# Optimization experiments

Hardware: AMD Instinct MI355X
Metric: run time of the kernel (lower is better)

Reference implementation:

```python
"""Hybrid decoder trunk: 4 layers of a parallel-branch hybrid block (Griffin-style gated merge).

Per layer (pre-RMSNorm everywhere, plain residual adds):
  x += 0.5 * SwiGLU_1(rms(x))                                  (macaron half-step FFN, before mixing)
  h  = rms(x); one combined input projection h @ W_in -> columns split among
       [RG-LRU x-branch | RG-LRU gelu gate branch | q | k | v | forget-gate logits | merge gates A,B]
       branch A: causal depthwise conv(4) -> RG-LRU (associative scan) -> * gelu(gate) -> D_MODEL
       branch B: forgetting attention (QK-RMSNorm, cumulative log-forget bias, no RoPE),
                 swept in 128-query blocks -> D_MODEL
       merged = sigmoid(gA) * yA + sigmoid(gB) * yB ;  x += merged @ W_o
  x += 0.5 * SwiGLU_2(rms(x))                                  (macaron half-step FFN, after mixing)
  x += sigmoid(rms(x) @ W_pg + b_pg) * (p[i] @ W_pe)           (per-layer input embedding)
final RMSNorm.

Inputs:  x (BATCH, SEQ, D_MODEL) f32, p (DEPTH, BATCH, SEQ, PLE_DIM) f32, per-layer weights stacked on DEPTH.
Output:  (BATCH, SEQ, D_MODEL).
"""
import math
import jax, jax.numpy as jnp
from jax import lax
import numpy as np

D_MODEL = 1024
BATCH = 4
SEQ = 8192
DEPTH = 4

PLE_DIM = 256
D_FF = 2816
D_RNN = D_MODEL
RNN_BLOCKS = 16
RNN_BW = D_RNN // RNN_BLOCKS
CONV_W = 4
RG_C = 8.0
N_HEADS = 8
HEAD_DIM = 128
D_ATTN = N_HEADS * HEAD_DIM
Q_BLOCK = 128
N_IN = 2 * D_RNN + 3 * D_ATTN + N_HEADS + 2 * D_MODEL
EPS = 1e-6


def rms_norm(x, g):
    xf = x.astype(jnp.float32)
    y = xf * lax.rsqrt(jnp.mean(xf * xf, axis=-1, keepdims=True) + EPS)
    return (y * g.astype(jnp.float32)).astype(x.dtype)


def swiglu_ffn(h, w_in, w_out):
    g, u = jnp.split(h @ w_in, 2, axis=-1)
    return (jax.nn.silu(g) * u) @ w_out


def causal_dwconv(x, w, b):
    S = x.shape[1]
    xp = jnp.pad(x, ((0, 0), (CONV_W - 1, 0), (0, 0)))
    y = b + xp[:, 0:S] * w[0]
    for k in range(1, CONV_W):
        y = y + xp[:, k:k + S] * w[k]
    return y


def rg_lru(x, w_a, b_a, w_x, b_x, lam):
    B, S, C = x.shape
    xb = x.reshape(B, S, RNN_BLOCKS, RNN_BW)
    r = jax.nn.sigmoid(jnp.einsum('bsnc,ncd->bsnd', xb, w_a).reshape(B, S, C) + b_a)
    i = jax.nn.sigmoid(jnp.einsum('bsnc,ncd->bsnd', xb, w_x).reshape(B, S, C) + b_x)
    log_a = -RG_C * r.astype(jnp.float32) * jax.nn.softplus(-lam.astype(jnp.float32))
    a = jnp.exp(log_a)
    mult = jnp.sqrt(-jnp.expm1(2.0 * log_a))
    u = mult * (i * x).astype(jnp.float32)

    def combine(left, right):
        a1, b1 = left
        a2, b2 = right
        return a1 * a2, a2 * b1 + b2

    _, h = lax.associative_scan(combine, (a, u), axis=1)
    return h.astype(x.dtype)


def forgetting_attention(q, k, v, f_logit, f_b, q_g, k_g):
    B, S, _ = q.shape
    q = rms_norm(q.reshape(B, S, N_HEADS, HEAD_DIM), q_g)
    k = rms_norm(k.reshape(B, S, N_HEADS, HEAD_DIM), k_g)
    v = v.reshape(B, S, N_HEADS, HEAD_DIM)
    log_f = jax.nn.log_sigmoid((f_logit + f_b).astype(jnp.float32))
    dcum = jnp.cumsum(log_f, axis=1).transpose(0, 2, 1)
    qh = q.transpose(0, 2, 1, 3)
    kh = k.transpose(0, 2, 1, 3)
    vh = v.transpose(0, 2, 1, 3)
    nb = S // Q_BLOCK
    q_blocks = qh.reshape(B, N_HEADS, nb, Q_BLOCK, HEAD_DIM).transpose(2, 0, 1, 3, 4)
    d_blocks = dcum.reshape(B, N_HEADS, nb, Q_BLOCK).transpose(2, 0, 1, 3)
    kpos = jnp.arange(S)
    scale = 1.0 / math.sqrt(HEAD_DIM)

    def one_block(args):
        qb, dqb, blk = args
        s = jnp.einsum('bhqd,bhkd->bhqk', qb, kh).astype(jnp.float32) * scale
        s = s + dqb[..., None] - dcum[:, :, None, :]
        qpos = blk * Q_BLOCK + jnp.arange(Q_BLOCK)
        s = jnp.where(kpos[None, :] <= qpos[:, None], s, -jnp.inf)
        pr = jax.nn.softmax(s, axis=-1).astype(vh.dtype)
        return jnp.einsum('bhqk,bhkd->bhqd', pr, vh)

    o = lax.map(one_block, (q_blocks, d_blocks, jnp.arange(nb)))
    return o.transpose(1, 0, 3, 2, 4).reshape(B, S, D_ATTN)


def setup_inputs(seed: int = 0) -> dict:
    key = jax.random.key(seed)
    ks = jax.random.split(key, 32)
    f32 = jnp.float32

    def nrm(k, shape, fan_in):
        return jax.random.normal(k, shape, f32) * (fan_in ** -0.5)

    def gain(k, shape):
        return 1.0 + 0.05 * jax.random.normal(k, shape, f32)

    def small(k, shape):
        return 0.02 * jax.random.normal(k, shape, f32)

    a_c = jax.random.uniform(ks[12], (DEPTH, D_RNN), f32, 0.9, 0.999)
    s = a_c ** (1.0 / RG_C)
    rg_lambda = jnp.log(s) - jnp.log1p(-s)

    return {
        "x": jax.random.normal(ks[0], (BATCH, SEQ, D_MODEL), f32),
        "p": jax.random.normal(ks[1], (DEPTH, BATCH, SEQ, PLE_DIM), f32),
        "ffn1_norm": gain(ks[2], (DEPTH, D_MODEL)),
        "ffn1_w_in": nrm(ks[3], (DEPTH, D_MODEL, 2 * D_FF), D_MODEL),
        "ffn1_w_out": nrm(ks[4], (DEPTH, D_FF, D_MODEL), D_FF),
        "mix_norm": gain(ks[5], (DEPTH, D_MODEL)),
        "w_in": nrm(ks[6], (DEPTH, D_MODEL, N_IN), D_MODEL),
        "merge_b": small(ks[7], (DEPTH, 2 * D_MODEL)),
        "conv_w": nrm(ks[8], (DEPTH, CONV_W, D_RNN), CONV_W),
        "conv_b": small(ks[9], (DEPTH, D_RNN)),
        "rg_wa": nrm(ks[10], (DEPTH, RNN_BLOCKS, RNN_BW, RNN_BW), RNN_BW),
        "rg_ba": small(ks[11], (DEPTH, D_RNN)),
        "rg_wx": nrm(ks[13], (DEPTH, RNN_BLOCKS, RNN_BW, RNN_BW), RNN_BW),
        "rg_bx": small(ks[14], (DEPTH, D_RNN)),
        "rg_lambda": rg_lambda,
        "f_b": jax.random.uniform(ks[15], (DEPTH, N_HEADS), f32, 1.0, 4.0),
        "q_norm": gain(ks[16], (DEPTH, HEAD_DIM)),
        "k_norm": gain(ks[17], (DEPTH, HEAD_DIM)),
        "w_rnn_out": nrm(ks[18], (DEPTH, D_RNN, D_MODEL), D_RNN),
        "w_attn_out": nrm(ks[19], (DEPTH, D_ATTN, D_MODEL), D_ATTN),
        "w_o": nrm(ks[20], (DEPTH, D_MODEL, D_MODEL), D_MODEL),
        "ffn2_norm": gain(ks[21], (DEPTH, D_MODEL)),
        "ffn2_w_in": nrm(ks[22], (DEPTH, D_MODEL, 2 * D_FF), D_MODEL),
        "ffn2_w_out": nrm(ks[23], (DEPTH, D_FF, D_MODEL), D_FF),
        "ple_norm": gain(ks[24], (DEPTH, D_MODEL)),
        "ple_w_gate": nrm(ks[25], (DEPTH, D_MODEL, D_MODEL), D_MODEL),
        "ple_b_gate": small(ks[26], (DEPTH, D_MODEL)),
        "ple_w_proj": nrm(ks[27], (DEPTH, PLE_DIM, D_MODEL), PLE_DIM),
        "final_norm": gain(ks[28], (D_MODEL,)),
    }


def reference(x, p, ffn1_norm, ffn1_w_in, ffn1_w_out, mix_norm, w_in, merge_b,
              conv_w, conv_b, rg_wa, rg_ba, rg_wx, rg_bx, rg_lambda, f_b, q_norm, k_norm,
              w_rnn_out, w_attn_out, w_o, ffn2_norm, ffn2_w_in, ffn2_w_out,
              ple_norm, ple_w_gate, ple_b_gate, ple_w_proj, final_norm):
    split_idx = list(np.cumsum([D_RNN, D_RNN, D_ATTN, D_ATTN, D_ATTN, N_HEADS, D_MODEL]))
    for i in range(DEPTH):
        x = x + 0.5 * swiglu_ffn(rms_norm(x, ffn1_norm[i]), ffn1_w_in[i], ffn1_w_out[i])

        h = rms_norm(x, mix_norm[i])
        proj = h @ w_in[i]
        rx, rgate, q, k, v, f_logit, ga, gb = jnp.split(proj, split_idx, axis=-1)

        rx = causal_dwconv(rx, conv_w[i], conv_b[i])
        ya = rg_lru(rx, rg_wa[i], rg_ba[i], rg_wx[i], rg_bx[i], rg_lambda[i])
        ya = (ya * jax.nn.gelu(rgate)) @ w_rnn_out[i]

        yb = forgetting_attention(q, k, v, f_logit, f_b[i], q_norm[i], k_norm[i]) @ w_attn_out[i]

        mb_a, mb_b = jnp.split(merge_b[i], 2)
        merged = jax.nn.sigmoid(ga + mb_a) * ya + jax.nn.sigmoid(gb + mb_b) * yb
        x = x + merged @ w_o[i]

        x = x + 0.5 * swiglu_ffn(rms_norm(x, ffn2_norm[i]), ffn2_w_in[i], ffn2_w_out[i])

        gate = jax.nn.sigmoid(rms_norm(x, ple_norm[i]) @ ple_w_gate[i] + ple_b_gate[i])
        x = x + gate * (p[i] @ ple_w_proj[i])
    return rms_norm(x, final_norm)
```

## Files before the change

### kernel.hip

```cpp
#include <hip/hip_runtime.h>
#include <hip/hip_cooperative_groups.h>
#include <hip/hip_bf16.h>
#include <cstdio>
#include <cstdint>
namespace cg = cooperative_groups;

#ifndef PROBE
#define PROBE 0
#endif
#define LAS __attribute__((address_space(3)))
typedef unsigned short bf16_t;
typedef short bf16x8 __attribute__((ext_vector_type(8)));
typedef short s16x4 __attribute__((ext_vector_type(4)));
typedef float f32x4 __attribute__((ext_vector_type(4)));
typedef float f32x16 __attribute__((ext_vector_type(16)));
typedef unsigned u32x4 __attribute__((ext_vector_type(4)));
typedef unsigned u32x2 __attribute__((ext_vector_type(2)));

constexpr int NB = 4, SEQ = 8192, T = NB * SEQ, DM = 1024, FF = 2816, NH = 8, HD = 128, NL = 4, PLE = 256, NIN = 7176;
constexpr float EPS = 1e-6f;
constexpr float LOG2E = 1.4426950408889634f;

constexpr size_t MiB = 1u << 20;
constexpr size_t WS_SS0 = 0, WS_SS1 = 2 * MiB, WS_LOGF = 4 * MiB, WS_ND2 = 5 * MiB, WS_AGG = 6 * MiB, WS_VEC = 8 * MiB;
// ... 562 lines not shown
        int Ln = slot[it & 1]; Ln = __builtin_amdgcn_readfirstlane(Ln);
        const bool last = Ln >= total;
        const BlockRef nxt = last ? cur : mk_ref(Ln, C, Q, K, V, O, ND);
        if (!last && tid == 0) slot[(it + 1) & 1] = (int)atomicAdd(ctr, 1u);
        attn_block(cur, nxt, lds, S);
        if (last) break;
        cur = nxt;
    }
}
#undef KSWZ
#undef SBAR
}


#define XB_TMO      128
#define XB_XCNT(j)  (256  + 64 * (j))
#define XB_XSUB(j)  (1280 + 64 * (j))
#define XB_XGEN(j)  (2304 + 64 * (j))
#define XB_TOP      3328
#define XB_TOPGEN   3392
#define XCD_BAR_WORDS 3456
#define XB_SPIN_CAP (1u << 22)
constexpr size_t WS_BAR = WS_VEC + 524288;
constexpr int LDS_BARST = LDS_BYTES - 64;
__device__ __forceinline__ unsigned xb_ld(unsigned* p)              { return __hip_atomic_load(p, __ATOMIC_RELAXED, __HIP_MEMORY_SCOPE_AGENT); }
__device__ __forceinline__ unsigned xb_add(unsigned* p, unsigned v) { return __hip_atomic_fetch_add(p, v, __ATOMIC_RELAXED, __HIP_MEMORY_SCOPE_AGENT); }
__device__ __forceinline__ unsigned xb_xcc_id() { return (unsigned)__builtin_amdgcn_s_getreg((3 << 11) | 20) & 0xFu; }
#define XB_SPIN(cond, bar) do { unsigned _sp = 0; while (cond) { __builtin_amdgcn_s_sleep(1); \
    if ((++_sp & 255u) == 0u) { if (xb_ld(&(bar)[XB_TMO])) break; if (_sp > XB_SPIN_CAP) { atomicAdd(&(bar)[XB_TMO], 1u); break; } } } } while (0)
__device__ __forceinline__ void xcd_barrier_complete(unsigned* bar, unsigned x, unsigned& nloc, unsigned& nx) {
    const unsigned G = gridDim.x * gridDim.y * gridDim.z;
    unsigned sum, cnt, mine, sp = 0u;
    for (;;) {
        sum = 0u; cnt = 0u; mine = 0u;
#pragma unroll
        for (unsigned j = 0; j < 16; ++j) { const unsigned c = xb_ld(&bar[XB_XCNT(j)]); sum += c; cnt += (c > 0u) ? 1u : 0u; mine = (j == x) ? c : mine; }
        if (sum == G) break;
        __builtin_amdgcn_s_sleep(1);
        if ((++sp & 255u) == 0u) { if (xb_ld(&bar[XB_TMO])) break; if (sp > XB_SPIN_CAP) { atomicAdd(&bar[XB_TMO], 1u); break; } }
    }
    nloc = mine > 0u ? mine : 1u; nx = cnt > 0u ? cnt : 1u;
}
__device__ __forceinline__ void xcd_barrier(unsigned* bar, volatile LAS unsigned* st) {
    asm volatile("s_waitcnt vmcnt(0)" ::: "memory");
    __syncthreads();
    if (threadIdx.x == 0) {
        const unsigned x = xb_xcc_id();
        __builtin_amdgcn_s_waitcnt(0);
        unsigned nloc = st[0], nx = st[1];
        if (nloc == 0u) { xcd_barrier_complete(bar, x, nloc, nx); st[0] = nloc; st[1] = nx; }
        const unsigned old = xb_add(&bar[XB_XSUB(x)], 1u);
        const unsigned gen = old / nloc;
        if (old + 1u == (gen + 1u) * nloc) {
            __builtin_amdgcn_fence(__ATOMIC_RELEASE, "agent");
            asm volatile("s_waitcnt vmcnt(0)" ::: "memory");
            const unsigned og = xb_add(&bar[XB_TOP], 1u);
            const unsigned tg = og / nx;
            if (og + 1u == (tg + 1u) * nx) xb_add(&bar[XB_TOPGEN], 1u);
            else XB_SPIN(xb_ld(&bar[XB_TOPGEN]) == tg, bar);
            __builtin_amdgcn_fence(__ATOMIC_ACQUIRE, "agent");
            xb_add(&bar[XB_XGEN(x)], 1u);
            asm volatile("s_waitcnt vmcnt(0)" ::: "memory");
        } else {
            XB_SPIN(xb_ld(&bar[XB_XGEN(x)]) == gen, bar);
            __builtin_amdgcn_fence(__ATOMIC_ACQUIRE, "agent");
            asm volatile("s_waitcnt vmcnt(0)" ::: "memory");
        }
    }
    __syncthreads();
}
#ifndef PHMASK
#define PHMASK 0xffff
#endif
#ifndef PROBE
#define PROBE 0
#endif
__device__ __forceinline__ int opaque_i(int v) { asm volatile("" : "+s"(v)); return v; }
#define REP(n) for (int rep_ = 0, nrep_ = ((PROBE == (n)) ? opaque_i(2) : 1); rep_ < nrep_; ++rep_)
#define PH(n) ((PHMASK >> (n)) & 1)
struct Params { const float* in[29]; float* out; unsigned char* ws; };
enum { I_X = 0, I_P, I_F1N, I_F1IN, I_F1OUT, I_MIXN, I_WIN, I_MERGEB, I_CONVW, I_CONVB, I_RGWA, I_RGBA, I_RGWX, I_RGBX, I_RGLAM, I_FB, I_QN, I_KN,
       I_WRNN, I_WATT, I_WO, I_F2N, I_F2IN, I_F2OUT, I_PLEN, I_PLEWG, I_PLEBG, I_PLEWP, I_FINALN };

__device__ __forceinline__ float wave_sum(float v) {
#pragma unroll
    for (int o = 1; o < 64; o <<= 1) v += __shfl_xor(v, o);
    return v;
}
__device__ __forceinline__ void tr_item(const float* W, int ldw, int scol, const float* gain, float wscale, bf16_t* WT, int K, int drow, int k0, LAS float* scr, int lane) {
#pragma unroll
    for (int i = 0; i < 32; ++i) { const int kk = 2 * i + (lane >> 5); float v = W[(size_t)(k0 + kk) * ldw + scol + (lane & 31)]; if (gain) v *= gain[k0 + kk]; scr[kk * 33 + (lane & 31)] = v * wscale; }
    LDS_WAIT(); asm volatile("" ::: "memory");
    const int c = lane & 7;
#pragma unroll
    for (int j = 0; j < 4; ++j) { const int n = (lane >> 3) + 8 * j; const LAS float* s = scr + (8 * c) * 33 + n;
        u32x4 o; o.x = cvtpk(s[0 * 33], s[1 * 33]); o.y = cvtpk(s[2 * 33], s[3 * 33]); o.z = cvtpk(s[4 * 33], s[5 * 33]); o.w = cvtpk(s[6 * 33], s[7 * 33]);
        *(u32x4*)(WT + (size_t)(drow + n) * K + k0 + 8 * c) = o; }
    LDS_WAIT(); asm volatile("" ::: "memory");
}
__device__ __forceinline__ bool tr_seg(int& it, const float* W, int ldw, const float* gain, float wscale, bf16_t* WT, int K, int nrows, int mode, LAS float* scr, int lane) {
    const int nblk = nrows / 32, nit = (K / 64) * nblk;
    if (it >= nit) { it -= nit; return false; }
    const int kb = it / nblk, d0 = (it % nblk) * 32; int scol = d0;
    if (mode == 1) { const int t = d0 >> 8, r = d0 & 255; scol = (r >> 7) * FF + t * 128 + (r & 127); }
    else if (mode == 2) { scol = d0 < 5120 ? d0 : d0 + 8; }
    tr_item(W, ldw, scol, gain, wscale, WT, K, d0, kb * 64, scr, lane);
    return true;
}

#define GRID_SYNC() REP(3) do { xcd_barrier((unsigned*)(P.ws + WS_BAR), (volatile LAS unsigned*)(lds + LDS_BARST)); } while (0)
#define PHASE_IDS_ int tid = threadIdx.x; asm volatile("" : "+v"(tid)); const int lane = tid & 63, wave = __builtin_amdgcn_readfirstlane(tid >> 6), gw = vcu * 8 + wave, gt = bx * 512 + tid; (void)lane; (void)gw; (void)gt;
#define ssA ((float*)(ws + WS_SS0))
#define ssB ((float*)(ws + WS_SS1))
#define logf_ ((float*)(ws + WS_LOGF))
#define nd2 ((float*)(ws + WS_ND2))
#define agg ((float*)(ws + WS_AGG))
#define sp8 ((float*)(ws + WS_VEC))
#define wfg ((float*)(ws + WS_VEC) + 4096)
#define W1in_t ((bf16_t*)(ws + WS_W1IN))
#define W1out_t ((bf16_t*)(ws + WS_W1OUT))
#define Win_t ((bf16_t*)(ws + WS_WIN))
#define Wg_t ((bf16_t*)(ws + WS_WG))
#define Wr_t ((bf16_t*)(ws + WS_WR))
#define Wat_t ((bf16_t*)(ws + WS_WAT))
#define Wo_t ((bf16_t*)(ws + WS_WO))
#define W2in_t ((bf16_t*)(ws + WS_W2IN))
#define W2out_t ((bf16_t*)(ws + WS_W2OUT))
#define Wpg_t ((bf16_t*)(ws + WS_WPG))
#define Wpe_t ((bf16_t*)(ws + WS_WPE))
#define xb ((bf16_t*)(ws + WS_XB))
#define pb ((bf16_t*)(ws + WS_PB))
#define R ((bf16_t*)(ws + WS_R))
#define X1 ((bf16_t*)(ws + WS_X1))
#define act R
#define b_rx R
#define b_rgate (R + (size_t)T * DM)
#define b_q (R + 2 * (size_t)T * DM)
#define b_k (R + 3 * (size_t)T * DM)
#define b_v (R + 4 * (size_t)T * DM)
#define b_ga (R + 5 * (size_t)T * DM)
#define b_gb (R + 6 * (size_t)T * DM)
#define xb2 b_k
#define b_rxc xb
#define b_L b_rx
#define b_U X1
#define b_ya xb
#define b_mrg X1
#define b_E X1
#define xres (P.out + zz)
#define IN(i) (P.in[(i) + zz])
#define PHASE_PTRS int zz; asm volatile("s_mov_b32 %0, 0" : "=s"(zz)); unsigned char* ws = P.ws + zz; int G = G0, bx = bx0, vcu = vcu0; asm volatile("" : "+s"(G), "+s"(bx), "+s"(vcu)); const int NGW = G * 8, NGT = G * 512; (void)NGW; (void)NGT; (void)ws;


template <int l> __device__ __forceinline__ void layer_body(const Params& P, LAS unsigned char* lds, unsigned char* lds_raw, cg::grid_group& grid, const int G0, const int bx0, const int vcu0) {
    pg8::StaticOrder SO;
#if PH(0)
        REP(1) {
            PHASE_PTRS PHASE_IDS_
            LAS float* scr = (LAS float*)(lds + wave * 16384);
            const float* f1n = IN(I_F1N) + l * DM; const float* mixn = IN(I_MIXN) + l * DM; const float* f2n = IN(I_F2N) + l * DM; const float* plen = IN(I_PLEN) + l * DM;
            const float* f1in = IN(I_F1IN) + (size_t)l * DM * 2 * FF; const float* f1out = IN(I_F1OUT) + (size_t)l * FF * DM;
            const float* win = IN(I_WIN) + (size_t)l * DM * NIN;
            const float* wrnn = IN(I_WRNN) + (size_t)l * DM * DM; const float* watt = IN(I_WATT) + (size_t)l * DM * DM; const float* wo = IN(I_WO) + (size_t)l * DM * DM;
            const float* f2in = IN(I_F2IN) + (size_t)l * DM * 2 * FF; const float* f2out = IN(I_F2OUT) + (size_t)l * FF * DM;
            const float* plewg = IN(I_PLEWG) + (size_t)l * DM * DM; const float* plewp = IN(I_PLEWP) + (size_t)l * PLE * DM;
            constexpr int NIT = 16 * 176 + 44 * 32 + 16 * 224 + 3 * 16 * 32 + 16 * 176 + 44 * 32 + 16 * 32 + 4 * 32;
            for (int it0 = gw; it0 < NIT; it0 += NGW) {
                int it = it0;
                if (tr_seg(it, f1in, 2 * FF, f1n, 1.f, W1in_t, DM, 2 * FF, 1, scr, lane)) continue;
                if (tr_seg(it, f1out, DM, nullptr, 0.5f, W1out_t, FF, DM, 0, scr, lane)) continue;
                if (tr_seg(it, win, NIN, mixn, 1.f, Win_t, DM, 7 * DM, 2, scr, lane)) continue;
                if (tr_seg(it, wrnn, DM, nullptr, 1.f, Wr_t, DM, DM, 0, scr, lane)) continue;
                if (tr_seg(it, watt, DM, nullptr, 1.f, Wat_t, DM, DM, 0, scr, lane)) continue;
                if (tr_seg(it, wo, DM, nullptr, 1.f, Wo_t, DM, DM, 0, scr, lane)) continue;
                if (tr_seg(it, f2in, 2 * FF, f2n, 1.f, W2in_t, DM, 2 * FF, 1, scr, lane)) continue;
                if (tr_seg(it, f2out, DM, nullptr, 0.5f, W2out_t, FF, DM, 0, scr, lane)) continue;
                if (tr_seg(it, plewg, DM, plen, 1.f, Wpg_t, DM, DM, 0, scr, lane)) continue;
                tr_seg(it, plewp, DM, nullptr, 1.f, Wpe_t, PLE, DM, 0, scr, lane);
            }
            const float* rgwa = IN(I_RGWA) + (size_t)l * 16 * 64 * 64; const float* rgwx = IN(I_RGWX) + (size_t)l * 16 * 64 * 64;
            for (int e = gt; e < 2048 * 128; e += NGT) {
                const int Rr = e >> 7, kk = e & 127, pn = Rr >> 8, j = Rr & 255, c = 128 * pn + (j & 127), ic = 128 * pn + kk, blk = c >> 6;
                float v = 0.f; if ((ic >> 6) == blk) v = ((j >> 7) ? rgwx : rgwa)[((size_t)blk * 64 + (ic & 63)) * 64 + (c & 63)];
                Wg_t[e] = (bf16_t)(cvtpk(v, 0.f) & 0xffffu);
            }
            const float* lam = IN(I_RGLAM) + l * DM;
            for (int e = gt; e < DM; e += NGT) sp8[e] = 8.f * log1pf(expf(-lam[e]));
            for (int e = gt; e < DM * 8; e += NGT) { const int k = e >> 3, h = e & 7; wfg[e] = mixn[k] * win[(size_t)k * NIN + 5120 + h]; }
            const float* pl = IN(I_P) + (size_t)l * T * PLE;
            for (int e0 = gt; e0 < T * PLE / 8; e0 += 4 * NGT) { f32x4 pa[4], pq[4];
#pragma unroll
                for (int k = 0; k < 4; ++k) { const int e = e0 + k * NGT; if (e < T * PLE / 8) { pa[k] = *(const f32x4*)(pl + (size_t)e * 8); pq[k] = *(const f32x4*)(pl + (size_t)e * 8 + 4); } }
#pragma unroll
                for (int k = 0; k < 4; ++k) { const int e = e0 + k * NGT; if (e < T * PLE / 8) { u32x4 w; w.x = cvtpk(pa[k][0], pa[k][1]); w.y = cvtpk(pa[k][2], pa[k][3]); w.z = cvtpk(pq[k][0], pq[k][1]); w.w = cvtpk(pq[k][2], pq[k][3]); *(u32x4*)(pb + (size_t)e * 8) = w; } } }
            if (l == 0) {
                const float* x0 = IN(I_X);
                for (int row = gw; row < T; row += NGW) {
                    const f32x4* xr = (const f32x4*)(x0 + (size_t)row * DM) + lane; float s = 0.f;
                    u32x2* o8 = (u32x2*)(xb2 + (size_t)row * DM) + lane;
#pragma unroll
                    for (int j = 0; j < 4; ++j) { const f32x4 v = xr[64 * j]; s += (v[0] * v[0] + v[1] * v[1]) + (v[2] * v[2] + v[3] * v[3]); u32x2 w; w.x = cvtpk(v[0], v[1]); w.y = cvtpk(v[2], v[3]); o8[64 * j] = w; }
                    s = wave_sum(s);
                    if (lane < 16) ssA[(size_t)row * 16 + lane] = lane == 0 ? s : 0.f;
                }
            }
        }
#endif
        GRID_SYNC();
#if PH(1)
        REP(2) { PHASE_PTRS pg8::Gemm g{xb2, W1in_t, T, 2 * FF, DM, DM, 0}; SO.init(T, 2 * FF, G, bx); pg8::EpiSwiGLU E{act, ssA};
          pg8::gemm_phase<pg8::EpiSwiGLU, true>(lds, g, SO, E); }
#endif
        GRID_SYNC();
#if PH(2)
#if PROBE == 8
        { PHASE_PTRS const float* xin0 = (l == 0) ? IN(I_X) : xres; pg8::Gemm g{act, W1out_t, T, DM, FF, FF, 0}; SO.init(T, DM, G, bx);
          pg8::EpiResid<false> E{xin0, (float*)(R + 2 * (size_t)T * DM * 2), R + 6 * (size_t)T * DM, agg, nullptr, nullptr, nullptr};
          pg8::gemm_phase<pg8::EpiResid<false>, true>(lds, g, SO, E); }
#endif
        { PHASE_PTRS const float* xin0 = (l == 0) ? IN(I_X) : xres; pg8::Gemm g{act, W1out_t, T, DM, FF, FF, 0}; SO.init(T, DM, G, bx); pg8::EpiResid<false> E{xin0, xres, xb, ssB, nullptr, nullptr, nullptr};
          pg8::gemm_phase<pg8::EpiResid<false>, true>(lds, g, SO, E); }
#endif
        GRID_SYNC();
#if PH(3)
        REP(6) { PHASE_PTRS pg8::Gemm g{xb, Win_t, T, 7 * DM, DM, DM, 0}; SO.init(T, 7 * DM, G, bx); pg8::EpiProj E{R, ssB, IN(I_QN) + l * HD, IN(I_KN) + l * HD, (LAS float*)(lds + 131072)};
          pg8::gemm_phase<pg8::EpiProj, true>(lds, g, SO, E); }
        REP(1) {
            PHASE_PTRS PHASE_IDS_
            LAS float* wl = (LAS float*)lds;
            __syncthreads();
            for (int e = tid; e < DM * 8; e += 512) wl[e] = wfg[e];
            __syncthreads();
            const float* fb = IN(I_FB) + l * NH;
            f32x4 wr0[16], wr1[16];
#pragma unroll
            for (int j = 0; j < 4; ++j)
#pragma unroll
                for (int e = 0; e < 4; ++e) { const int k = 256 * j + 4 * lane + e; wr0[j * 4 + e] = *(const LAS f32x4*)(wl + k * 8); wr1[j * 4 + e] = *(const LAS f32x4*)(wl + k * 8 + 4); }
            f32x4 xv[4];
            if (gw < T) { const f32x4* xr0 = (const f32x4*)(xres + (size_t)gw * DM) + lane;
#pragma unroll
                for (int j = 0; j < 4; ++j) xv[j] = xr0[64 * j]; }
            for (int row = gw; row < T; row += NGW) {
                float s = 0.f; float a8[8] = {0.f, 0.f, 0.f, 0.f, 0.f, 0.f, 0.f, 0.f};
                f32x4 xc4[4];
#pragma unroll
                for (int j = 0; j < 4; ++j) xc4[j] = xv[j];
                if (row + NGW < T) { const f32x4* xrn = (const f32x4*)(xres + (size_t)(row + NGW) * DM) + lane;
#pragma unroll
                    for (int j = 0; j < 4; ++j) xv[j] = xrn[64 * j]; }
#pragma unroll
                for (int j = 0; j < 4; ++j) { const f32x4 v = xc4[j]; s += (v[0] * v[0] + v[1] * v[1]) + (v[2] * v[2] + v[3] * v[3]);
#pragma unroll
                    for (int e = 0; e < 4; ++e) { const f32x4 w0 = wr0[j * 4 + e], w1 = wr1[j * 4 + e];
                        a8[0] += v[e] * w0[0]; a8[1] += v[e] * w0[1]; a8[2] += v[e] * w0[2]; a8[3] += v[e] * w0[3]; a8[4] += v[e] * w1[0]; a8[5] += v[e] * w1[1]; a8[6] += v[e] * w1[2]; a8[7] += v[e] * w1[3]; } }
                s = wave_sum(s); const float r = rsqrtf(s * (1.f / DM) + EPS);
                float b4[4], c2[2], mine;
                { const bool up = lane & 1;
#pragma unroll
                  for (int i = 0; i < 4; ++i) { const float snd = up ? a8[i] : a8[4 + i], kp = up ? a8[4 + i] : a8[i]; b4[i] = kp + __shfl_xor(snd, 1); } }
                { const bool up = lane & 2;
#pragma unroll
                  for (int i = 0; i < 2; ++i) { const float snd = up ? b4[i] : b4[2 + i], kp = up ? b4[2 + i] : b4[i]; c2[i] = kp + __shfl_xor(snd, 2); } }
                { const bool up = lane & 4; const float snd = up ? c2[0] : c2[1], kp = up ? c2[1] : c2[0]; mine = kp + __shfl_xor(snd, 4); }
                mine += __shfl_xor(mine, 8); mine += __shfl_xor(mine, 16); mine += __shfl_xor(mine, 32);
                if (lane < 8) { const int hh = ((lane & 1) << 2) | (lane & 2) | ((lane >> 2) & 1);
                    const float z = mine * r + fb[hh]; const float lf = (z >= 0.f) ? -log1pf(expf(-z)) : z - log1pf(expf(z));
                    const int b = row / SEQ, t = row % SEQ; logf_[((size_t)(b * NH + hh)) * SEQ + t] = lf; }
            }
        }
#endif
        GRID_SYNC();
#if PH(4)
        {
            PHASE_PTRS PHASE_IDS_
            const float* cw = IN(I_CONVW) + (size_t)l * 4 * DM; const float* cb = IN(I_CONVB) + l * DM;
            REP(1) for (int task = gt; task < (T / 16) * 128; task += NGT) {
                const int cgp = task & 127, run = task >> 7, c0 = cgp * 8, t0 = run * 16;
                float w[4][8], bb[8];
#pragma unroll
                for (int k = 0; k < 4; ++k) { const f32x4 a = *(const f32x4*)(cw + k * DM + c0), b = *(const f32x4*)(cw + k * DM + c0 + 4);
                    w[k][0] = a[0]; w[k][1] = a[1]; w[k][2] = a[2]; w[k][3] = a[3]; w[k][4] = b[0]; w[k][5] = b[1]; w[k][6] = b[2]; w[k][7] = b[3]; }
                { const f32x4 a = *(const f32x4*)(cb + c0), b = *(const f32x4*)(cb + c0 + 4); bb[0] = a[0]; bb[1] = a[1]; bb[2] = a[2]; bb[3] = a[3]; bb[4] = b[0]; bb[5] = b[1]; bb[6] = b[2]; bb[7] = b[3]; }
                float h0[8], h1[8], h2[8];
                const bool first = (t0 % SEQ) == 0;
                u32x4 z = {0u, 0u, 0u, 0u};
                u32x4 r0 = first ? z : *(const u32x4*)(b_rx + (size_t)(t0 - 3) * DM + c0), r1 = first ? z : *(const u32x4*)(b_rx + (size_t)(t0 - 2) * DM + c0), r2 = first ? z : *(const u32x4*)(b_rx + (size_t)(t0 - 1) * DM + c0);
#define UNP(dst, rr) do { dst[0] = bflo(rr.x); dst[1] = bfhi(rr.x); dst[2] = bflo(rr.y); dst[3] = bfhi(rr.y); dst[4] = bflo(rr.z); dst[5] = bfhi(rr.z); dst[6] = bflo(rr.w); dst[7] = bfhi(rr.w); } while (0)
                UNP(h0, r0); UNP(h1, r1); UNP(h2, r2);
#pragma unroll
                for (int i = 0; i < 16; ++i) {
                    const u32x4 rc = *(const u32x4*)(b_rx + (size_t)(t0 + i) * DM + c0); float h3[8]; UNP(h3, rc); float y[8];
#pragma unroll
                    for (int j = 0; j < 8; ++j) { y[j] = bb[j] + w[0][j] * h0[j] + w[1][j] * h1[j] + w[2][j] * h2[j] + w[3][j] * h3[j]; h0[j] = h1[j]; h1[j] = h2[j]; h2[j] = h3[j]; }
                    u32x4 o; o.x = cvtpk(y[0], y[1]); o.y = cvtpk(y[2], y[3]); o.z = cvtpk(y[4], y[5]); o.w = cvtpk(y[6], y[7]);
                    *(u32x4*)(b_rxc + (size_t)(t0 + i) * DM + c0) = o;
                }
            }
#undef UNP
            if (gt == 0) *(unsigned*)(ws + WS_VEC + 262144) = 0u;
            if (vcu < NB * NH) {
                LAS float* wsum = (LAS float*)lds;
                const float* src = logf_ + (size_t)vcu * SEQ + tid * 16; float v[16];
#pragma unroll
                for (int j = 0; j < 4; ++j) { const f32x4 a = *(const f32x4*)(src + 4 * j); v[4 * j] = a[0]; v[4 * j + 1] = a[1]; v[4 * j + 2] = a[2]; v[4 * j + 3] = a[3]; }
#pragma unroll
                for (int j = 1; j < 16; ++j) v[j] += v[j - 1];
                float incl = v[15];
#pragma unroll
                for (int o = 1; o < 64; o <<= 1) { const float n = __shfl_up(incl, o); if (lane >= o) incl += n; }
                __syncthreads();
                if (lane == 63) wsum[wave] = incl;
                __syncthreads();
                float basev = incl - v[15];
                for (int w = 0; w < wave; ++w) basev += wsum[w];
                float* dst = nd2 + (size_t)vcu * SEQ + tid * 16;
#pragma unroll
                for (int j = 0; j < 4; ++j) { f32x4 o; o[0] = -LOG2E * (basev + v[4 * j]); o[1] = -LOG2E * (basev + v[4 * j + 1]); o[2] = -LOG2E * (basev + v[4 * j + 2]); o[3] = -LOG2E * (basev + v[4 * j + 3]); *(f32x4*)(dst + 4 * j) = o; }
                __syncthreads();
            }
        }
#endif
        GRID_SYNC();
#if PH(5)
        REP(5) { PHASE_PTRS pg8::Gemm g{b_rxc, Wg_t, T, 2 * DM, 128, DM, 128}; SO.init(T, 2 * DM, G, bx);
          pg8::EpiGate E{b_rxc, b_L, b_U, IN(I_RGBA) + l * DM, IN(I_RGBX) + l * DM, sp8};
          pg8::gemm_phase<pg8::EpiGate, true>(lds, g, SO, E); }
#endif
#if PH(13)
        { PHASE_PTRS __syncthreads();
        att::attn_phase((char*)lds_raw, (const att::bf16*)b_q, (const att::bf16*)b_k, (const att::bf16*)b_v, (att::bf16*)b_q, nd2, (unsigned*)(ws + WS_VEC + 262144), IN(I_QN) + l * HD, IN(I_KN) + l * HD); }
#endif
        GRID_SYNC();
#if PH(6)
        REP(1) { PHASE_PTRS PHASE_IDS_
        for (int task = gt; task < NB * 64 * 512; task += NGT) {
            const int cp = task & 511, ch = (task >> 9) & 63, b = task >> 15; const size_t base = ((size_t)b * SEQ + (size_t)ch * 128) * DM + cp * 2;
            float A0 = 1.f, A1 = 1.f, H0 = 0.f, H1 = 0.f;
#pragma unroll 16
            for (int i = 0; i < 128; ++i) { const unsigned lw = *(const unsigned*)(b_L + base + (size_t)i * DM), uw = *(const unsigned*)(b_U + base + (size_t)i * DM);
                const float a0 = __builtin_amdgcn_exp2f(bflo(lw) * LOG2E), a1 = __builtin_amdgcn_exp2f(bfhi(lw) * LOG2E);
                A0 *= a0; A1 *= a1; H0 = a0 * H0 + bflo(uw); H1 = a1 * H1 + bfhi(uw); }
            f32x4 o = {A0, H0, A1, H1}; *(f32x4*)(agg + ((size_t)(b * 64 + ch) * DM + cp * 2) * 2) = o;
        } }
#endif
        GRID_SYNC();
#if PH(7)
        REP(1) { PHASE_PTRS PHASE_IDS_
        for (int task = gt; task < NB * 64 * 512; task += NGT) {
            const int cp = task & 511, ch = (task >> 9) & 63, b = task >> 15; const size_t base = ((size_t)b * SEQ + (size_t)ch * 128) * DM + cp * 2;
            float H0 = 0.f, H1 = 0.f;
            for (int j = 0; j < ch; j += 8) {
                f32x4 ag[8];
#pragma unroll
                for (int k = 0; k < 8; ++k) { const int jj = (j + k < ch) ? j + k : j; ag[k] = *(const f32x4*)(agg + ((size_t)(b * 64 + jj) * DM + cp * 2) * 2); }
#pragma unroll
                for (int k = 0; k < 8; ++k) if (j + k < ch) { H0 = ag[k][0] * H0 + ag[k][1]; H1 = ag[k][2] * H1 + ag[k][3]; }
            }
            for (int i0 = 0; i0 < 128; i0 += 16) {
                unsigned lw[16], uw[16], gv[16];
#pragma unroll
                for (int k = 0; k < 16; ++k) { const size_t off = base + (size_t)(i0 + k) * DM; lw[k] = *(const unsigned*)(b_L + off); uw[k] = *(const unsigned*)(b_U + off); gv[k] = *(const unsigned*)(b_rgate + off); }
#pragma unroll
                for (int k = 0; k < 16; ++k) { const size_t off = base + (size_t)(i0 + k) * DM;
                    const float a0 = __builtin_amdgcn_exp2f(bflo(lw[k]) * LOG2E), a1 = __builtin_amdgcn_exp2f(bfhi(lw[k]) * LOG2E);
                    H0 = a0 * H0 + bflo(uw[k]); H1 = a1 * H1 + bfhi(uw[k]);
                    *(unsigned*)(b_ya + off) = cvtpk(H0 * gelu_tanh(bflo(gv[k])), H1 * gelu_tanh(bfhi(gv[k]))); }
            }
        } }
#endif
        GRID_SYNC();
#if PH(8)
        REP(4) {
          { PHASE_PTRS const float* mb = IN(I_MERGEB) + l * 2 * DM; pg8::Gemm g{b_ya, Wr_t, T, DM, DM, DM, 0}; SO.init(T, DM, G, bx); pg8::EpiMerge<false> E{b_ga, mb, nullptr, b_mrg};
            pg8::gemm_phase<pg8::EpiMerge<false>, true>(lds, g, SO, E); }
          { PHASE_PTRS const float* mb = IN(I_MERGEB) + l * 2 * DM; pg8::Gemm g{b_q, Wat_t, T, DM, DM, DM, 0}; SO.init(T, DM, G, bx); pg8::EpiMerge<true> E{b_gb, mb + DM, b_mrg, b_mrg};
            pg8::gemm_phase<pg8::EpiMerge<true>, true>(lds, g, SO, E); } }
#endif
        GRID_SYNC();
#if PH(9)
        { PHASE_PTRS pg8::Gemm g{b_mrg, Wo_t, T, DM, DM, DM, 0}; SO.init(T, DM, G, bx); pg8::EpiResid<false> E{xres, xres, xb, ssA, nullptr, nullptr, nullptr};
          pg8::gemm_phase<pg8::EpiResid<false>, true>(lds, g, SO, E); }
#endif
        GRID_SYNC();
#if PH(10)
        { PHASE_PTRS pg8::Gemm g{xb, W2in_t, T, 2 * FF, DM, DM, 0}; SO.init(T, 2 * FF, G, bx); pg8::EpiSwiGLU E{act, ssA};
          pg8::gemm_phase<pg8::EpiSwiGLU, true>(lds, g, SO, E); }
        { PHASE_PTRS pg8::Gemm g{pb, Wpe_t, T, DM, PLE, PLE, 0}; SO.init(T, DM, G, bx); pg8::EpiPlain E{b_E};
          pg8::gemm_phase<pg8::EpiPlain, true>(lds, g, SO, E); }
#endif
        GRID_SYNC();
#if PH(11)
        { PHASE_PTRS pg8::Gemm g{act, W2out_t, T, DM, FF, FF, 0}; SO.init(T, DM, G, bx); pg8::EpiResid<false> E{xres, xres, xb, ssB, nullptr, nullptr, nullptr};
          pg8::gemm_phase<pg8::EpiResid<false>, true>(lds, g, SO, E); }
#endif
        GRID_SYNC();
#if PH(12)
        { PHASE_PTRS pg8::Gemm g{xb, Wpg_t, T, DM, DM, DM, 0}; SO.init(T, DM, G, bx); pg8::EpiResid<true> E{xres, xres, xb2, ssA, ssB, IN(I_PLEBG) + l * DM, b_E};
          pg8::gemm_phase<pg8::EpiResid<true>, true>(lds, g, SO, E); }
#endif
        GRID_SYNC();
}

__global__ void __launch_bounds__(512, 2) fwd_kernel(Params P) {
    extern __shared__ __attribute__((aligned(16))) unsigned char lds_raw[];
    LAS unsigned char* lds = (LAS unsigned char*)lds_raw;
    cg::grid_group grid = cg::this_grid();
    const int G0 = gridDim.x, bx0 = blockIdx.x;
    const int vcu0 = (G0 % 8 == 0) ? (bx0 % 8) * (G0 / 8) + bx0 / 8 : bx0;
    if (threadIdx.x < 2) ((volatile LAS unsigned*)(lds + LDS_BARST))[threadIdx.x] = 0u;
    if (threadIdx.x == 0) (void)xb_add((unsigned*)(P.ws + WS_BAR) + XB_XCNT(xb_xcc_id()), 1u);
    __syncthreads();
    if (P.ws == nullptr) grid.sync();
    layer_body<0>(P, lds, lds_raw, grid, G0, bx0, vcu0);
    layer_body<1>(P, lds, lds_raw, grid, G0, bx0, vcu0);
    layer_body<2>(P, lds, lds_raw, grid, G0, bx0, vcu0);
    layer_body<3>(P, lds, lds_raw, grid, G0, bx0, vcu0);
    {
        PHASE_PTRS PHASE_IDS_
        const float* gf = IN(I_FINALN);
        f32x4 nv[4];
        if (gw < T) { const f32x4* xr0 = (const f32x4*)(xres + (size_t)gw * DM) + lane;
#pragma unroll
            for (int j = 0; j < 4; ++j) nv[j] = xr0[64 * j]; }
        for (int row = gw; row < T; row += NGW) {
            f32x4* xr = (f32x4*)(xres + (size_t)row * DM) + lane; f32x4 v[4]; float s = 0.f;
#pragma unroll
            for (int j = 0; j < 4; ++j) v[j] = nv[j];
            if (row + NGW < T) { const f32x4* xrn = (const f32x4*)(xres + (size_t)(row + NGW) * DM) + lane;
#pragma unroll
                for (int j = 0; j < 4; ++j) nv[j] = xrn[64 * j]; }
#pragma unroll
            for (int j = 0; j < 4; ++j) { s += (v[j][0] * v[j][0] + v[j][1] * v[j][1]) + (v[j][2] * v[j][2] + v[j][3] * v[j][3]); }
            s = wave_sum(s); const float r = rsqrtf(s * (1.f / DM) + EPS);
#pragma unroll
            for (int j = 0; j < 4; ++j) { const f32x4 gv = *((const f32x4*)gf + lane + 64 * j); xr[64 * j] = v[j] * r * gv; }
        }
    }
}

extern "C" void kernel_launch(void* const* d_in, const int* in_sizes, int n_in, void* d_out, int out_size, void* d_ws, size_t ws_size, hipStream_t stream) {
    static int grid = 0;
    if (grid == 0) {
        if (n_in != 29 || out_size != T * DM || ws_size < WS_END) { fprintf(stderr, "kernel_launch: unexpected problem (n_in %d out %d ws %zu)\n", n_in, out_size, ws_size); grid = -1; return; }
        int dev = 0, cus = 0, per_cu = 0;
        (void)hipGetDevice(&dev); (void)hipDeviceGetAttribute(&cus, hipDeviceAttributeMultiprocessorCount, dev);
        (void)hipFuncSetAttribute((const void*)fwd_kernel, hipFuncAttributeMaxDynamicSharedMemorySize, LDS_BYTES);
        (void)hipOccupancyMaxActiveBlocksPerMultiprocessor(&per_cu, (const void*)fwd_kernel, 512, LDS_BYTES);
        if (cus <= 0) cus = 256;
        grid = cus;
        if (per_cu < 1) fprintf(stderr, "kernel_launch: occupancy query reports %d workgroups per CU\n", per_cu);
        (void)hipGetLastError();
    }
    if (grid < 0) return;
    if (hipMemsetAsync((char*)d_ws + WS_BAR, 0, XCD_BAR_WORDS * 4, stream) != hipSuccess) { fprintf(stderr, "kernel_launch: memset failed\n"); return; }
    Params p{};
    for (int i = 0; i < 29; ++i) p.in[i] = (const float*)d_in[i];
    p.out = (float*)d_out; p.ws = (unsigned char*)d_ws;
    void* args[] = {&p};
    hipError_t e = hipLaunchCooperativeKernel((const void*)fwd_kernel, dim3(grid), dim3(512), args, LDS_BYTES, stream);
    if (e != hipSuccess) fprintf(stderr, "cooperative launch failed: %s (grid %d)\n", hipGetErrorString(e), grid);
}
```

Before: 10.31 ms.

## Move next-layer weight prep into existing phases to drop per-layer grid sync

The per-layer weight transpose/convert prep phase is split into a template helper. Layer 0 still runs it standalone. For later layers, most of the prep now runs at the tail of the previous layer's final phase, and the PLE-gate weight part (which depends on buffers the last phase still reads) runs after the first FFN GEMM. This removes one grid-wide barrier per layer and lets the prep fill idle time after uneven GEMM phases. Separately, the forget-gate phase now reads its weights from LDS inside the loop instead of holding them in 32 vector registers, which lowers register pressure at the cost of more LDS reads.

```diff
diff --git a/kernel.hip b/kernel.hip
--- a/kernel.hip
+++ b/kernel.hip
@@ -738,48 +738,48 @@
 #define PHASE_PTRS int zz; asm volatile("s_mov_b32 %0, 0" : "=s"(zz)); unsigned char* ws = P.ws + zz; int G = G0, bx = bx0, vcu = vcu0; asm volatile("" : "+s"(G), "+s"(bx), "+s"(vcu)); const int NGW = G * 8, NGT = G * 512; (void)NGW; (void)NGT; (void)ws;
 
 
-template <int l> __device__ __forceinline__ void layer_body(const Params& P, LAS unsigned char* lds, unsigned char* lds_raw, cg::grid_group& grid, const int G0, const int bx0, const int vcu0) {
-    pg8::StaticOrder SO;
-#if PH(0)
-        REP(1) {
+template <int LL, int MODE> __device__ __forceinline__ void layer_prep(const Params& P, LAS unsigned char* lds, const int G0, const int bx0, const int vcu0) {
+    {
             PHASE_PTRS PHASE_IDS_
             LAS float* scr = (LAS float*)(lds + wave * 16384);
-            const float* f1n = IN(I_F1N) + l * DM; const float* mixn = IN(I_MIXN) + l * DM; const float* f2n = IN(I_F2N) + l * DM; const float* plen = IN(I_PLEN) + l * DM;
-            const float* f1in = IN(I_F1IN) + (size_t)l * DM * 2 * FF; const float* f1out = IN(I_F1OUT) + (size_t)l * FF * DM;
-            const float* win = IN(I_WIN) + (size_t)l * DM * NIN;
-            const float* wrnn = IN(I_WRNN) + (size_t)l * DM * DM; const float* watt = IN(I_WATT) + (size_t)l * DM * DM; const float* wo = IN(I_WO) + (size_t)l * DM * DM;
-            const float* f2in = IN(I_F2IN) + (size_t)l * DM * 2 * FF; const float* f2out = IN(I_F2OUT) + (size_t)l * FF * DM;
-            const float* plewg = IN(I_PLEWG) + (size_t)l * DM * DM; const float* plewp = IN(I_PLEWP) + (size_t)l * PLE * DM;
-            constexpr int NIT = 16 * 176 + 44 * 32 + 16 * 224 + 3 * 16 * 32 + 16 * 176 + 44 * 32 + 16 * 32 + 4 * 32;
+            const float* f1n = IN(I_F1N) + LL * DM; const float* mixn = IN(I_MIXN) + LL * DM; const float* f2n = IN(I_F2N) + LL * DM; const float* plen = IN(I_PLEN) + LL * DM;
+            const float* f1in = IN(I_F1IN) + (size_t)LL * DM * 2 * FF; const float* f1out = IN(I_F1OUT) + (size_t)LL * FF * DM;
+            const float* win = IN(I_WIN) + (size_t)LL * DM * NIN;
+            const float* wrnn = IN(I_WRNN) + (size_t)LL * DM * DM; const float* watt = IN(I_WATT) + (size_t)LL * DM * DM; const float* wo = IN(I_WO) + (size_t)LL * DM * DM;
+            const float* f2in = IN(I_F2IN) + (size_t)LL * DM * 2 * FF; const float* f2out = IN(I_F2OUT) + (size_t)LL * FF * DM;
+            const float* plewg = IN(I_PLEWG) + (size_t)LL * DM * DM; const float* plewp = IN(I_PLEWP) + (size_t)LL * PLE * DM;
+            constexpr int NIT = (MODE == 2) ? 16 * 32 : 16 * 176 + 44 * 32 + 16 * 224 + 3 * 16 * 32 + 16 * 176 + 44 * 32 + 16 * 32 + 4 * 32;
+            constexpr int ON = (MODE != 2) ? 1 : 0, ONG = (MODE != 1) ? 1 : 0;
             for (int it0 = gw; it0 < NIT; it0 += NGW) {
                 int it = it0;
-                if (tr_seg(it, f1in, 2 * FF, f1n, 1.f, W1in_t, DM, 2 * FF, 1, scr, lane)) continue;
-                if (tr_seg(it, f1out, DM, nullptr, 0.5f, W1out_t, FF, DM, 0, scr, lane)) continue;
-                if (tr_seg(it, win, NIN, mixn, 1.f, Win_t, DM, 7 * DM, 2, scr, lane)) continue;
-                if (tr_seg(it, wrnn, DM, nullptr, 1.f, Wr_t, DM, DM, 0, scr, lane)) continue;
-                if (tr_seg(it, watt, DM, nullptr, 1.f, Wat_t, DM, DM, 0, scr, lane)) continue;
-                if (tr_seg(it, wo, DM, nullptr, 1.f, Wo_t, DM, DM, 0, scr, lane)) continue;
-                if (tr_seg(it, f2in, 2 * FF, f2n, 1.f, W2in_t, DM, 2 * FF, 1, scr, lane)) continue;
-                if (tr_seg(it, f2out, DM, nullptr, 0.5f, W2out_t, FF, DM, 0, scr, lane)) continue;
-                if (tr_seg(it, plewg, DM, plen, 1.f, Wpg_t, DM, DM, 0, scr, lane)) continue;
-                tr_seg(it, plewp, DM, nullptr, 1.f, Wpe_t, PLE, DM, 0, scr, lane);
-            }
-            const float* rgwa = IN(I_RGWA) + (size_t)l * 16 * 64 * 64; const float* rgwx = IN(I_RGWX) + (size_t)l * 16 * 64 * 64;
+                if (tr_seg(it, f1in, 2 * FF, f1n, 1.f, W1in_t, DM, ON * 2 * FF, 1, scr, lane)) continue;
+                if (tr_seg(it, f1out, DM, nullptr, 0.5f, W1out_t, FF, ON * DM, 0, scr, lane)) continue;
+                if (tr_seg(it, win, NIN, mixn, 1.f, Win_t, DM, ON * 7 * DM, 2, scr, lane)) continue;
+                if (tr_seg(it, wrnn, DM, nullptr, 1.f, Wr_t, DM, ON * DM, 0, scr, lane)) continue;
+                if (tr_seg(it, watt, DM, nullptr, 1.f, Wat_t, DM, ON * DM, 0, scr, lane)) continue;
+                if (tr_seg(it, wo, DM, nullptr, 1.f, Wo_t, DM, ON * DM, 0, scr, lane)) continue;
+                if (tr_seg(it, f2in, 2 * FF, f2n, 1.f, W2in_t, DM, ON * 2 * FF, 1, scr, lane)) continue;
+                if (tr_seg(it, f2out, DM, nullptr, 0.5f, W2out_t, FF, ON * DM, 0, scr, lane)) continue;
+                if (tr_seg(it, plewg, DM, plen, 1.f, Wpg_t, DM, ONG * DM, 0, scr, lane)) continue;
+                tr_seg(it, plewp, DM, nullptr, 1.f, Wpe_t, PLE, ON * DM, 0, scr, lane);
+            }
+            if (MODE != 2) {
+            const float* rgwa = IN(I_RGWA) + (size_t)LL * 16 * 64 * 64; const float* rgwx = IN(I_RGWX) + (size_t)LL * 16 * 64 * 64;
             for (int e = gt; e < 2048 * 128; e += NGT) {
                 const int Rr = e >> 7, kk = e & 127, pn = Rr >> 8, j = Rr & 255, c = 128 * pn + (j & 127), ic = 128 * pn + kk, blk = c >> 6;
                 float v = 0.f; if ((ic >> 6) == blk) v = ((j >> 7) ? rgwx : rgwa)[((size_t)blk * 64 + (ic & 63)) * 64 + (c & 63)];
                 Wg_t[e] = (bf16_t)(cvtpk(v, 0.f) & 0xffffu);
             }
-            const float* lam = IN(I_RGLAM) + l * DM;
+            const float* lam = IN(I_RGLAM) + LL * DM;
             for (int e = gt; e < DM; e += NGT) sp8[e] = 8.f * log1pf(expf(-lam[e]));
             for (int e = gt; e < DM * 8; e += NGT) { const int k = e >> 3, h = e & 7; wfg[e] = mixn[k] * win[(size_t)k * NIN + 5120 + h]; }
-            const float* pl = IN(I_P) + (size_t)l * T * PLE;
+            const float* pl = IN(I_P) + (size_t)LL * T * PLE;
             for (int e0 = gt; e0 < T * PLE / 8; e0 += 4 * NGT) { f32x4 pa[4], pq[4];
 #pragma unroll
                 for (int k = 0; k < 4; ++k) { const int e = e0 + k * NGT; if (e < T * PLE / 8) { pa[k] = *(const f32x4*)(pl + (size_t)e * 8); pq[k] = *(const f32x4*)(pl + (size_t)e * 8 + 4); } }
 #pragma unroll
                 for (int k = 0; k < 4; ++k) { const int e = e0 + k * NGT; if (e < T * PLE / 8) { u32x4 w; w.x = cvtpk(pa[k][0], pa[k][1]); w.y = cvtpk(pa[k][2], pa[k][3]); w.z = cvtpk(pq[k][0], pq[k][1]); w.w = cvtpk(pq[k][2], pq[k][3]); *(u32x4*)(pb + (size_t)e * 8) = w; } } }
-            if (l == 0) {
+            if (LL == 0) {
                 const float* x0 = IN(I_X);
                 for (int row = gw; row < T; row += NGW) {
                     const f32x4* xr = (const f32x4*)(x0 + (size_t)row * DM) + lane; float s = 0.f;
@@ -791,12 +791,17 @@
                 }
             }
         }
-#endif
-        GRID_SYNC();
+        }
+}
+
+template <int l> __device__ __forceinline__ void layer_body(const Params& P, LAS unsigned char* lds, unsigned char* lds_raw, cg::grid_group& grid, const int G0, const int bx0, const int vcu0) {
+    pg8::StaticOrder SO;
+        if (l == 0) { layer_prep<0, 0>(P, lds, G0, bx0, vcu0); GRID_SYNC(); }
 #if PH(1)
         REP(2) { PHASE_PTRS pg8::Gemm g{xb2, W1in_t, T, 2 * FF, DM, DM, 0}; SO.init(T, 2 * FF, G, bx); pg8::EpiSwiGLU E{act, ssA};
           pg8::gemm_phase<pg8::EpiSwiGLU, true>(lds, g, SO, E); }
 #endif
+        if constexpr (l > 0) layer_prep<l, 2>(P, lds, G0, bx0, vcu0);
         GRID_SYNC();
 #if PH(2)
 #if PROBE == 8
@@ -818,11 +823,6 @@
             for (int e = tid; e < DM * 8; e += 512) wl[e] = wfg[e];
             __syncthreads();
             const float* fb = IN(I_FB) + l * NH;
-            f32x4 wr0[16], wr1[16];
-#pragma unroll
-            for (int j = 0; j < 4; ++j)
-#pragma unroll
-                for (int e = 0; e < 4; ++e) { const int k = 256 * j + 4 * lane + e; wr0[j * 4 + e] = *(const LAS f32x4*)(wl + k * 8); wr1[j * 4 + e] = *(const LAS f32x4*)(wl + k * 8 + 4); }
             f32x4 xv[4];
             if (gw < T) { const f32x4* xr0 = (const f32x4*)(xres + (size_t)gw * DM) + lane;
 #pragma unroll
@@ -838,7 +838,7 @@
 #pragma unroll
                 for (int j = 0; j < 4; ++j) { const f32x4 v = xc4[j]; s += (v[0] * v[0] + v[1] * v[1]) + (v[2] * v[2] + v[3] * v[3]);
 #pragma unroll
-                    for (int e = 0; e < 4; ++e) { const f32x4 w0 = wr0[j * 4 + e], w1 = wr1[j * 4 + e];
+                    for (int e = 0; e < 4; ++e) { const int k = 256 * j + 4 * lane + e; const f32x4 w0 = *(const LAS f32x4*)(wl + k * 8), w1 = *(const LAS f32x4*)(wl + k * 8 + 4);
                         a8[0] += v[e] * w0[0]; a8[1] += v[e] * w0[1]; a8[2] += v[e] * w0[2]; a8[3] += v[e] * w0[3]; a8[4] += v[e] * w1[0]; a8[5] += v[e] * w1[1]; a8[6] += v[e] * w1[2]; a8[7] += v[e] * w1[3]; } }
                 s = wave_sum(s); const float r = rsqrtf(s * (1.f / DM) + EPS);
                 float b4[4], c2[2], mine;
@@ -985,6 +985,7 @@
         { PHASE_PTRS pg8::Gemm g{xb, Wpg_t, T, DM, DM, DM, 0}; SO.init(T, DM, G, bx); pg8::EpiResid<true> E{xres, xres, xb2, ssA, ssB, IN(I_PLEBG) + l * DM, b_E};
           pg8::gemm_phase<pg8::EpiResid<true>, true>(lds, g, SO, E); }
 #endif
+        if constexpr (l < NL - 1) layer_prep<l + 1, 1>(P, lds, G0, bx0, vcu0);
         GRID_SYNC();
 }
 
```

Measured after the change: 10.27 ms. No clear change (-0.4%).
